# Optimization experiments

Measured on AMD Instinct MI355X. Metric: run time of the kernel, lower is better.

The kernel has to match this reference:

```python
import math
import jax, jax.numpy as jnp
from jax import lax

D_MODEL = 1024
BATCH = 8
SEQ = 4096
DEPTH = 1

GRID_W = 64
CTX_LEN = 256
N_MOD = 9
D_FF = 2816
MLA_HEADS = 12
QK_NOPE = 64
QK_ROPE = 32
V_HEAD = 64
Q_RANK = 256
KV_RANK = 128
MLA_WIDTH = MLA_HEADS * V_HEAD
SSM_GROUPS = 16
SSM_CH = 16
SSM_WIDTH = SSM_GROUPS * SSM_CH
SSM_STATE = 64
D_MIX = MLA_WIDTH + SSM_WIDTH
D_IN = Q_RANK + KV_RANK + QK_ROPE + SSM_WIDTH
ROPE_BASE = 10000.0
ATTN_SCALE = (QK_NOPE + QK_ROPE) ** -0.5
Q_BLOCK = 128
EPS = 1e-6
DT_MIN = 1e-3
DT_MAX = 1e-1


def rmsnorm(x, g):
    xf = x.astype(jnp.float32)
    y = xf * lax.rsqrt(jnp.mean(xf * xf, axis=-1, keepdims=True) + EPS)
    return (y * g.astype(jnp.float32)).astype(x.dtype)


def adaln(cvec, w_mod, b_mod):
    m = jax.nn.silu(cvec) @ w_mod + b_mod
    m = m.reshape(cvec.shape[0], 1, N_MOD, D_MODEL)
    return [m[:, :, i] for i in range(N_MOD)]


def modulate(x, g, shift, scale):
    return rmsnorm(x, g) * (1.0 + scale) + shift


def swiglu(h, w_gu, w_down):
    gate, up = jnp.split(h @ w_gu, 2, axis=-1)
    return (jax.nn.silu(gate) * up) @ w_down


def axial_rope_tables(n_tokens, dtype):
    rows = n_tokens // GRID_W
    row = jnp.repeat(jnp.arange(rows), GRID_W).astype(jnp.float32)
    col = jnp.tile(jnp.arange(GRID_W), rows).astype(jnp.float32)
    per_axis = QK_ROPE // 2
    inv_freq = ROPE_BASE ** (-jnp.arange(0, per_axis, 2, dtype=jnp.float32) / per_axis)
    ang = jnp.concatenate([row[:, None] * inv_freq, col[:, None] * inv_freq], axis=-1)
    return jnp.cos(ang).astype(dtype), jnp.sin(ang).astype(dtype)


def apply_rope(t, cos, sin):
    tp = t.reshape(t.shape[:-1] + (t.shape[-1] // 2, 2))
    t1, t2 = tp[..., 0], tp[..., 1]
    return jnp.stack([t1 * cos - t2 * sin, t1 * sin + t2 * cos], axis=-1).reshape(t.shape)


def project(h, w_in, g_cq, w_uq, g_ckv, w_ukv):
    bsz, n = h.shape[:2]
    p = h @ w_in
    c_q, c_kv, k_rope, u = jnp.split(p, [Q_RANK, Q_RANK + KV_RANK, Q_RANK + KV_RANK + QK_ROPE], axis=-1)
    q = (rmsnorm(c_q, g_cq) @ w_uq).reshape(bsz, n, MLA_HEADS, QK_NOPE + QK_ROPE)
    kv = (rmsnorm(c_kv, g_ckv) @ w_ukv).reshape(bsz, n, MLA_HEADS, QK_NOPE + V_HEAD)
    q_nope, q_rope = jnp.split(q, [QK_NOPE], axis=-1)
    k_nope, v = jnp.split(kv, [QK_NOPE], axis=-1)
    return q_nope, q_rope, k_nope, v, k_rope, u


def attend(q_nope, q_rope, k_nope, k_rope, v):
    s = (jnp.einsum('bqhd,bkhd->bhqk', q_nope, k_nope)
         + jnp.einsum('bqhr,bkr->bhqk', q_rope, k_rope)).astype(jnp.float32) * ATTN_SCALE
    p = jax.nn.softmax(s, axis=-1).astype(v.dtype)
    return jnp.einsum('bhqk,bkhd->bqhd', p, v)


def latent_attention(q_nope, q_rope, k_nope, k_rope, v):
    bsz, n = q_nope.shape[:2]
    nblk = n // Q_BLOCK

    def blocks(t):
        return t.reshape((bsz, nblk, Q_BLOCK) + t.shape[2:]).swapaxes(0, 1)

    o = lax.map(lambda q: attend(q[0], q[1], k_nope, k_rope, v), (blocks(q_nope), blocks(q_rope)))
    return o.swapaxes(0, 1).reshape(bsz, n, MLA_WIDTH)


def s5_discretize(lam_re, lam_im, log_dt, b_re, b_im):
    dt = jnp.exp(log_dt.astype(jnp.float32))[:, None]
    lr = jnp.minimum(lam_re.astype(jnp.float32), -1e-4)
    li = lam_im.astype(jnp.float32)
    mag = jnp.exp(lr * dt)
    ar, ai = mag * jnp.cos(li * dt), mag * jnp.sin(li * dt)
    den = lr * lr + li * li
    fr = ((ar - 1.0) * lr + ai * li) / den
    fi = (ai * lr - (ar - 1.0) * li) / den
    br, bi = b_re.astype(jnp.float32), b_im.astype(jnp.float32)
    bbr = fr[..., None] * br - fi[..., None] * bi
    bbi = fr[..., None] * bi + fi[..., None] * br
    return ar, ai, bbr, bbi


def complex_scan(ar, ai, br, bi, reverse):
    n = br.shape[1]
    a_r = jnp.broadcast_to(ar, (1, n) + ar.shape)
    a_i = jnp.broadcast_to(ai, (1, n) + ai.shape)

    def combine(e1, e2):
        a1r, a1i, b1r, b1i = e1
        a2r, a2i, b2r, b2i = e2
        return (a2r * a1r - a2i * a1i, a2r * a1i + a2i * a1r,
                a2r * b1r - a2i * b1i + b2r, a2r * b1i + a2i * b1r + b2i)

    return lax.associative_scan(combine, (a_r, a_i, br, bi), reverse=reverse, axis=1)


def s5_drive(u, bbr, bbi):
    return jnp.einsum('btgc,gpc->btgp', u, bbr), jnp.einsum('btgc,gpc->btgp', u, bbi)


def s5_readout(xr, xi, c_re, c_im):
    return (jnp.einsum('btgp,gcp->btgc', xr, c_re.astype(jnp.float32))
            - jnp.einsum('btgp,gcp->btgc', xi, c_im.astype(jnp.float32)))


def s5_glu(y, w_glu, dtype):
    bsz, n = y.shape[:2]
    z = jax.nn.gelu(y.reshape(bsz, n, SSM_WIDTH))
    a, g = jnp.split(z @ w_glu.astype(jnp.float32), 2, axis=-1)
    return (a * jax.nn.sigmoid(g)).astype(dtype)


def s5_branch(u_c, u_x, lam_re, lam_im, log_dt, b_re, b_im, c_re, c_im, d_skip, w_glu, with_ctx_out):
    bsz = u_x.shape[0]
    uc = u_c.reshape(bsz, u_c.shape[1], SSM_GROUPS, SSM_CH).astype(jnp.float32)
    ux = u_x.reshape(bsz, u_x.shape[1], SSM_GROUPS, SSM_CH).astype(jnp.float32)
    dsk = d_skip.reshape(SSM_GROUPS, SSM_CH).astype(jnp.float32)
    y_x = ux * dsk
    y_c = uc * dsk
    for d, rev in ((0, False), (1, True)):
        ar, ai, bbr, bbi = s5_discretize(lam_re[d], lam_im[d], log_dt[d], b_re[d], b_im[d])
        bcr, bci = s5_drive(uc, bbr, bbi)
        _, _, xcr, xci = complex_scan(ar, ai, bcr, bci, rev)
        end = 0 if rev else -1
        h0r, h0i = xcr[:, end][:, None], xci[:, end][:, None]
        bxr, bxi = s5_drive(ux, bbr, bbi)
        apr, api, xr, xi = complex_scan(ar, ai, bxr, bxi, rev)
        xr, xi = xr + apr * h0r - api * h0i, xi + apr * h0i + api * h0r
        y_x = y_x + s5_readout(xr, xi, c_re[d], c_im[d])
        if with_ctx_out:
            y_c = y_c + s5_readout(xcr, xci, c_re[d], c_im[d])
    out_x = s5_glu(y_x, w_glu, u_x.dtype)
    out_c = s5_glu(y_c, w_glu, u_c.dtype) if with_ctx_out else None
    return out_x, out_c


def hybrid_mixer(hx, hc, cos, sin, w_in, g_cq, w_uq, g_ckv, w_ukv, lam_re, lam_im, log_dt,
                 b_re, b_im, c_re, c_im, d_skip, w_glu, g_mla_out, g_ssm_out, w_out, with_ctx_out):
    bsz, n = hx.shape[:2]
    qn_x, qr_x, kn_x, v_x, kr_x, u_x = project(hx, w_in, g_cq, w_uq, g_ckv, w_ukv)
    qn_c, qr_c, kn_c, v_c, kr_c, u_c = project(hc, w_in, g_cq, w_uq, g_ckv, w_ukv)
    qr_x = apply_rope(qr_x, cos[:, None, :], sin[:, None, :])
    kr_x = apply_rope(kr_x, cos, sin)
    kn_all = jnp.concatenate([kn_c, kn_x], axis=1)
    kr_all = jnp.concatenate([kr_c, kr_x], axis=1)
    v_all = jnp.concatenate([v_c, v_x], axis=1)
    attn_x = latent_attention(qn_x, qr_x, kn_all, kr_all, v_all)
    ssm_x, ssm_c = s5_branch(u_c, u_x, lam_re, lam_im, log_dt, b_re, b_im, c_re, c_im,
                             d_skip, w_glu, with_ctx_out)
    out_x = jnp.concatenate([rmsnorm(attn_x, g_mla_out), rmsnorm(ssm_x, g_ssm_out)], axis=-1) @ w_out
    out_c = None
    if with_ctx_out:
        attn_c = attend(qn_c, qr_c, kn_c, kr_c, v_c).reshape(bsz, hc.shape[1], MLA_WIDTH)
        out_c = jnp.concatenate([rmsnorm(attn_c, g_mla_out), rmsnorm(ssm_c, g_ssm_out)], axis=-1) @ w_out
    return out_x, out_c


def setup_inputs(seed: int = 0) -> dict:
    key = jax.random.key(seed)
    ks = jax.random.split(key, 32)
    f32 = jnp.float32
    L = DEPTH

    def nrm(k, shape, s):
        return jax.random.normal(k, shape, f32) * s

    def gain(k, shape):
        return 1.0 + 0.01 * jax.random.normal(k, shape, f32)

    n_idx = jnp.arange(SSM_STATE, dtype=f32)
    ssm_shape = (L, 2, SSM_GROUPS, SSM_STATE)
    return {
        "x": nrm(ks[0], (BATCH, SEQ, D_MODEL), 1.0),
        "c": nrm(ks[1], (BATCH, D_MODEL), 1.0),
        "ctx": nrm(ks[2], (BATCH, CTX_LEN, D_MODEL), 1.0),
        "c_ctx": nrm(ks[3], (D_MODEL,), 1.0),
        "w_mod": nrm(ks[4], (L, D_MODEL, N_MOD * D_MODEL), 0.5 * D_MODEL ** -0.5),
        "b_mod": nrm(ks[5], (L, N_MOD * D_MODEL), 0.01),
        "g_ffn1": gain(ks[6], (L, D_MODEL)),
        "w_gu1": nrm(ks[7], (L, D_MODEL, 2 * D_FF), D_MODEL ** -0.5),
        "w_down1": nrm(ks[8], (L, D_FF, D_MODEL), D_FF ** -0.5),
        "g_mix": gain(ks[9], (L, D_MODEL)),
        "w_in": nrm(ks[10], (L, D_MODEL, D_IN), D_MODEL ** -0.5),
        "g_cq": gain(ks[11], (L, Q_RANK)),
        "w_uq": nrm(ks[12], (L, Q_RANK, MLA_HEADS * (QK_NOPE + QK_ROPE)), Q_RANK ** -0.5),
        "g_ckv": gain(ks[13], (L, KV_RANK)),
        "w_ukv": nrm(ks[14], (L, KV_RANK, MLA_HEADS * (QK_NOPE + V_HEAD)), KV_RANK ** -0.5),
        "lam_re": -0.5 + nrm(ks[15], ssm_shape, 0.01),
        "lam_im": math.pi * n_idx + nrm(ks[16], ssm_shape, 0.01),
        "log_dt": jax.random.uniform(ks[17], (L, 2, SSM_GROUPS), f32, math.log(DT_MIN), math.log(DT_MAX)),
        "b_re": nrm(ks[18], (L, 2, SSM_GROUPS, SSM_STATE, SSM_CH), (2 * SSM_CH) ** -0.5),
        "b_im": nrm(ks[19], (L, 2, SSM_GROUPS, SSM_STATE, SSM_CH), (2 * SSM_CH) ** -0.5),
        "c_re": nrm(ks[20], (L, 2, SSM_GROUPS, SSM_CH, SSM_STATE), SSM_STATE ** -0.5),
        "c_im": nrm(ks[21], (L, 2, SSM_GROUPS, SSM_CH, SSM_STATE), SSM_STATE ** -0.5),
        "d_skip": nrm(ks[22], (L, SSM_WIDTH), 1.0),
        "w_glu": nrm(ks[23], (L, SSM_WIDTH, 2 * SSM_WIDTH), SSM_WIDTH ** -0.5),
        "g_mla_out": gain(ks[24], (L, MLA_WIDTH)),
        "g_ssm_out": gain(ks[25], (L, SSM_WIDTH)),
        "w_out": nrm(ks[26], (L, D_MIX, D_MODEL), D_MIX ** -0.5),
        "g_ffn2": gain(ks[27], (L, D_MODEL)),
        "w_gu2": nrm(ks[28], (L, D_MODEL, 2 * D_FF), D_MODEL ** -0.5),
        "w_down2": nrm(ks[29], (L, D_FF, D_MODEL), D_FF ** -0.5),
        "g_final": gain(ks[30], (D_MODEL,)),
    }


def reference(x, c, ctx, c_ctx, w_mod, b_mod, g_ffn1, w_gu1, w_down1, g_mix, w_in, g_cq, w_uq,
              g_ckv, w_ukv, lam_re, lam_im, log_dt, b_re, b_im, c_re, c_im, d_skip, w_glu,
              g_mla_out, g_ssm_out, w_out, g_ffn2, w_gu2, w_down2, g_final):
    cos, sin = axial_rope_tables(x.shape[1], x.dtype)
    for l in range(DEPTH):
        last = l == DEPTH - 1
        mx = adaln(c, w_mod[l], b_mod[l])
        mc = adaln(c_ctx[None], w_mod[l], b_mod[l])
        x = x + 0.5 * mx[2] * swiglu(modulate(x, g_ffn1[l], mx[0], mx[1]), w_gu1[l], w_down1[l])
        ctx = ctx + 0.5 * mc[2] * swiglu(modulate(ctx, g_ffn1[l], mc[0], mc[1]), w_gu1[l], w_down1[l])
        hx = modulate(x, g_mix[l], mx[3], mx[4])
        hc = modulate(ctx, g_mix[l], mc[3], mc[4])
# ... rest of the reference not shown
```

## Files before the change

### kernel.hip

```cpp
#include <hip/hip_runtime.h>
#include <hip/hip_cooperative_groups.h>
#include <cstdio>
#include <cstdint>
namespace cg = cooperative_groups;

#ifndef MK_ONE_LAUNCH
#define MK_ONE_LAUNCH 1
#endif
#ifndef PROBE_DUP
#define PROBE_DUP -1
#endif

constexpr int DM = 1024, NB = 8, SEQ = 4096, CTXL = 256, NLAT = NB * SEQ, NCTX = NB * CTXL, MT = NLAT + NCTX;
constexpr int DFF = 2816, NMODV = 9 * DM;
constexpr int NH = 12, DQK = 96, DV = 64, SKV = CTXL + SEQ;
constexpr int DINP = 768;
constexpr float EPS = 1e-6f;
constexpr float QSCALE = 0.10206207261596577f * 1.4426950408889634f;
constexpr int SG = 16, SC = 16, SP = 64, CH = 64;
constexpr int AUR = 768, AUK = 1280;

__device__ __forceinline__ int tid_fresh() { int t = threadIdx.x; asm volatile("" : "+v"(t)); return t; }
namespace pg8 {
#define PG8_LAS __attribute__((address_space(3)))
// ... 559 lines not shown
__device__ __forceinline__ void tr_item(const float* W, int N, int k0, int n0, bf16* WT, int ldt, int drow0, LAS float* scr, int lane) {
#pragma unroll 8
    for (int i = 0; i < 32; ++i) { const int kk = 2 * i + (lane >> 5); scr[kk * 33 + (lane & 31)] = W[(size_t)(k0 + kk) * N + n0 + (lane & 31)]; }
    LDS_WAIT(); asm volatile("" ::: "memory");
    const int c = lane & 7;
#pragma unroll
    for (int j = 0; j < 4; ++j) { const int n = (lane >> 3) + 8 * j; const LAS float* s = scr + (8 * c) * 33 + n;
        v4u o; o.x = pk2(s[0 * 33], s[1 * 33]); o.y = pk2(s[2 * 33], s[3 * 33]); o.z = pk2(s[4 * 33], s[5 * 33]); o.w = pk2(s[6 * 33], s[7 * 33]);
        *(v4u*)(WT + (size_t)(drow0 + n) * ldt + k0 + 8 * c) = o; }
    LDS_WAIT(); asm volatile("" ::: "memory");
}
__device__ __forceinline__ int glu_row(int n0, int Nh) { const int hh = n0 >= Nh ? 1 : 0, j = n0 - hh * Nh; return (j >> 7) * 256 + hh * 128 + (j & 127); }

typedef const __attribute__((address_space(4))) Args* ArgsP;
__device__ __forceinline__ ArgsP get_args() { ArgsP p = (ArgsP)__builtin_amdgcn_kernarg_segment_ptr(); asm volatile("" : "+s"(p)); return p; }
template <int ph> __device__ __forceinline__ void run_phase(unsigned char* lds_raw) {
    ArgsP ap = get_args();
    LAS unsigned char* lds = (LAS unsigned char*)lds_raw;
    const int tid = tid_fresh(), lane = tid & 63, wave = __builtin_amdgcn_readfirstlane(tid >> 6);
    const int G = gridDim.x, bx = blockIdx.x, vcu = (G % 8 == 0) ? (bx % 8) * (G / 8) + bx / 8 : bx;
    const int gw = vcu * NWAVES + wave, NGW = G * NWAVES;
    unsigned char* ws = ap->ws;
    float* MODS = (float*)(ws + WS_MODS); float* ROPE = (float*)(ws + WS_ROPE); float* KTAB = (float*)(ws + WS_KTAB);
    bf16* WGU1 = (bf16*)(ws + WS_WGU1); bf16* WD1 = (bf16*)(ws + WS_WD1); bf16* WGU2 = (bf16*)(ws + WS_WGU2); bf16* WD2 = (bf16*)(ws + WS_WD2);
    bf16* WIN = (bf16*)(ws + WS_WIN); bf16* WUQ = (bf16*)(ws + WS_WUQ); bf16* WUKV = (bf16*)(ws + WS_WUKV); bf16* WOUT = (bf16*)(ws + WS_WOUT); bf16* WGLU = (bf16*)(ws + WS_WGLU);
    bf16* BTY = (bf16*)(ws + WS_BTY); bf16* BTE = (bf16*)(ws + WS_BTE); bf16* AU = (bf16*)(ws + WS_AU); float* EB = (float*)(ws + WS_E);
    bf16* A = (bf16*)(ws + WS_A); float* X1C = (float*)(ws + WS_X1C); bf16* CQ = (bf16*)(ws + WS_CQ); bf16* CKV = (bf16*)(ws + WS_CKV);
    bf16* VF = (bf16*)(ws + WS_V); bf16* ZS = (bf16*)(ws + WS_ZS); bf16* H = (bf16*)(ws + WS_H); float* P = (float*)(ws + WS_P); bf16* QF = (bf16*)(ws + WS_Q); bf16* KF = (bf16*)(ws + WS_K);
    float* RS = (float*)(ws + WS_RS); float* SHWI = (float*)(ws + WS_SHWI); float* SHWG = (float*)(ws + WS_SHWG); bf16* A4 = (bf16*)(ws + WS_A4);
    float* X1 = ap->out;

        if constexpr (ph == 0) {
            LAS float* fl = (LAS float*)lds;
            {
                LAS float* sil = fl;
                LAS float* red = fl + 9 * 1024;
                for (int i = tid; i < 9 * 1024; i += NTHREADS) { const int r = i >> 10, k = i & 1023; const float c = r < NB ? ap->in[I_C][r * DM + k] : ap->in[I_CCTX][k]; sil[i] = c * pg8::sigmoidf_fast(c); }
                __syncthreads();
                const int cgp = tid & 7, kg = tid >> 3;
                for (int item = bx; item < NMODV / 32; item += G) {
                    const int j0 = item * 32 + cgp * 4;
                    f32x4 acc[9];
#pragma unroll
                    for (int r = 0; r < 9; ++r) acc[r] = (f32x4){0.f, 0.f, 0.f, 0.f};
#pragma unroll 4
                    for (int kk = 0; kk < 16; ++kk) { const int k = kg * 16 + kk; const f32x4 w = *(const f32x4*)(ap->in[I_WMOD] + (size_t)k * NMODV + j0);
#pragma unroll
                        for (int r = 0; r < 9; ++r) acc[r] += w * sil[r * 1024 + k]; }
#pragma unroll
                    for (int r = 0; r < 9; ++r) *(LAS f32x4*)(red + (kg * 9 + r) * 32 + cgp * 4) = acc[r];
                    __syncthreads();
                    if (tid < 9 * 32) { const int r = tid >> 5, c = tid & 31; float s = 0.f;
                        for (int q = 0; q < 64; ++q) s += red[(q * 9 + r) * 32 + c];
                        MODS[(size_t)r * NMODV + item * 32 + c] = s + ap->in[I_BMOD][item * 32 + c]; }
                    __syncthreads();
                }
            }
            {
                LAS float* Cr = fl; LAS float* Ci = fl + 1024; LAS float* Br = fl + 2048; LAS float* Bi = fl + 3072; LAS float* Wr = fl + 4096; LAS float* Wi = fl + 4160;
                for (int item = bx; item < 2 * SG * 8; item += G) {
                    const int d = item >> 7, g = (item >> 3) & 15, oct = item & 7;
                    __syncthreads();
                    for (int i = tid; i < 1024; i += NTHREADS) {
                        Cr[i] = ap->in[I_CRE][(size_t)(d * SG + g) * 1024 + i]; Ci[i] = ap->in[I_CIM][(size_t)(d * SG + g) * 1024 + i];
                        const int p = i >> 4; float lrdt, fr, fi; double rev; s5_par(ap->in[I_LAMRE], ap->in[I_LAMIM], ap->in[I_LOGDT], d, g, p, lrdt, rev, fr, fi);
                        const float br = ap->in[I_BRE][(size_t)(d * SG + g) * 1024 + i], bi = ap->in[I_BIM][(size_t)(d * SG + g) * 1024 + i];
                        Br[i] = fr * br - fi * bi; Bi[i] = fr * bi + fi * br; }
                    for (int tt = 0; tt < 8; ++tt) { const int tau = oct * 8 + tt;
                        __syncthreads();
                        if (tid < SP) { float lrdt, fr, fi; double rev; s5_par(ap->in[I_LAMRE], ap->in[I_LAMIM], ap->in[I_LOGDT], d, g, tid, lrdt, rev, fr, fi); float wr, wi; s5_apow(lrdt, rev, tau, wr, wi); Wr[tid] = wr; Wi[tid] = wi; }
                        __syncthreads();
                        if (tid < 256) { const int co = tid >> 4, ci = tid & 15; float s = 0.f;
                            for (int p = 0; p < SP; ++p) { const float cr = Cr[co * 64 + p], cim = Ci[co * 64 + p], wr = Wr[p], wi = Wi[p];
                                const float cwr = cr * wr - cim * wi, cwi = cr * wi + cim * wr; s += cwr * Br[p * 16 + ci] - cwi * Bi[p * 16 + ci]; }
                            KTAB[((size_t)(g * 2 + d) * CH + tau) * 256 + tid] = s; }
                    }
                }
                __syncthreads();
            }
            LAS float* scr = (LAS float*)(lds + wave * 16384);
            {
                const int I1 = (DM / 64) * (2 * DFF / 32), I2 = (DFF / 64) * (DM / 32), I3 = (DM / 64) * (672 / 32), I4 = (256 / 64) * (1152 / 32), I5 = (128 / 64) * (1536 / 32), I6 = (DM / 64) * (DM / 32), I7 = (256 / 64) * (512 / 32);
                const int NIT = 2 * I1 + 2 * I2 + I3 + I4 + I5 + I6 + I7;
                for (int it = gw; it < NIT; it += NGW) {
                    int r = it;
                    if (r < 2 * I1) { const int which = r >= I1; r -= which * I1; const int nblk = 2 * DFF / 32, kb = r / nblk, nb = r % nblk;
                        tr_item(ap->in[which ? I_WGU2 : I_WGU1], 2 * DFF, kb * 64, nb * 32, which ? WGU2 : WGU1, DM, glu_row(nb * 32, DFF) - 0, scr, lane); continue; } r -= 2 * I1;
                    if (r < 2 * I2) { const int which = r >= I2; r -= which * I2; const int nblk = DM / 32, kb = r / nblk, nb = r % nblk;
                        tr_item(ap->in[which ? I_WD2 : I_WD1], DM, kb * 64, nb * 32, which ? WD2 : WD1, DFF, nb * 32, scr, lane); continue; } r -= 2 * I2;
                    if (r < I3) { const int nblk = 672 / 32, kb = r / nblk, nb = r % nblk; tr_item(ap->in[I_WIN], 672, kb * 64, nb * 32, WIN, DM, nb * 32, scr, lane); continue; } r -= I3;
                    if (r < I4) { const int nblk = 1152 / 32, kb = r / nblk, nb = r % nblk; tr_item(ap->in[I_WUQ], 1152, kb * 64, nb * 32, WUQ, 256, nb * 32, scr, lane); continue; } r -= I4;
                    if (r < I5) { const int nblk = 1536 / 32, kb = r / nblk, nb = r % nblk; tr_item(ap->in[I_WUKV], 1536, kb * 64, nb * 32, WUKV, 256, nb * 32, scr, lane); continue; } r -= I5;
                    if (r < I6) { const int nblk = DM / 32, kb = r / nblk, nb = r % nblk; tr_item(ap->in[I_WOUT], DM, kb * 64, nb * 32, WOUT, DM, nb * 32, scr, lane); continue; } r -= I6;
                    { const int nblk = 512 / 32, kb = r / nblk, nb = r % nblk; tr_item(ap->in[I_WGLU], 512, kb * 64, nb * 32, WGLU, 256, glu_row(nb * 32, 256), scr, lane); }
                }
            }
            { const v4u z = {0u, 0u, 0u, 0u}; const int gt = vcu * NTHREADS + tid, NGT = G * NTHREADS;
              for (int i = gt; i < 96 * DM / 8; i += NGT) *(v4u*)(WIN + (size_t)672 * DM + (size_t)i * 8) = z;
              for (int i = gt; i < 128 * 256 / 8; i += NGT) *(v4u*)(WUQ + (size_t)1152 * 256 + (size_t)i * 8) = z;
              for (int i = gt; i < 1536 * 16; i += NGT) *(v4u*)(WUKV + (size_t)(i >> 4) * 256 + 128 + (i & 15) * 8) = z;
              for (int i = gt; i < SEQ * 16; i += NGT) { const int t = i >> 4, ii = i & 15; const float pos = (float)(ii < 8 ? (t >> 6) : (t & 63));
                  const float invf = exp2f(-(float)(ii & 7) * (13.287712379549449f / 8.0f)); const float ang = pos * invf;
                  double rv = (double)ang * 0.15915494309189535; rv -= __builtin_rint(rv); const float rf = (float)rv;
                  *(f32x2*)(ROPE + (size_t)i * 2) = (f32x2){__builtin_amdgcn_cosf(rf), __builtin_amdgcn_sinf(rf)}; }
            }
            for (int it = gw; it < SG * 2 * CH; it += NGW) { const int g = it >> 7, d = (it >> 6) & 1, t = it & 63, p = lane;
                float lrdt, fr, fi; double rev; s5_par(ap->in[I_LAMRE], ap->in[I_LAMIM], ap->in[I_LOGDT], d, g, p, lrdt, rev, fr, fi);
                float wr, wi; s5_apow(lrdt, rev, d == 0 ? t + 1 : CH - t, wr, wi);
#pragma unroll 4
                for (int co = 0; co < SC; ++co) { const float cr = ap->in[I_CRE][((size_t)(d * SG + g) * SC + co) * SP + p], cim = ap->in[I_CIM][((size_t)(d * SG + g) * SC + co) * SP + p];
                    const float re = cr * wr - cim * wi, im = cr * wi + cim * wr;
                    *(unsigned*)(BTY + ((size_t)g * 1024 + t * 16 + co) * AUK + 1024 + d * 128 + 2 * p) = pk2(re, -im); } }
            for (int it = gw; it < SG * 2 * SP; it += NGW) { const int g = it >> 7, d = (it >> 6) & 1, p = it & 63, s = lane;
                float lrdt, fr, fi; double rev; s5_par(ap->in[I_LAMRE], ap->in[I_LAMIM], ap->in[I_LOGDT], d, g, p, lrdt, rev, fr, fi);
                float wr, wi; s5_apow(lrdt, rev, d == 0 ? CH - 1 - s : s, wr, wi);
                float ore[16], oim[16];
#pragma unroll
                for (int ci = 0; ci < SC; ++ci) { const float br = ap->in[I_BRE][((size_t)(d * SG + g) * SP + p) * SC + ci], bi = ap->in[I_BIM][((size_t)(d * SG + g) * SP + p) * SC + ci];
                    const float bbr = fr * br - fi * bi, bbi = fr * bi + fi * br; ore[ci] = wr * bbr - wi * bbi; oim[ci] = wr * bbi + wi * bbr; }
                bf16* r0 = BTE + ((size_t)g * 256 + d * 128 + 2 * p) * 1024 + s * 16; bf16* r1 = r0 + 1024;
                v4u a, b2; a.x = pk2(ore[0], ore[1]); a.y = pk2(ore[2], ore[3]); a.z = pk2(ore[4], ore[5]); a.w = pk2(ore[6], ore[7]); b2.x = pk2(ore[8], ore[9]); b2.y = pk2(ore[10], ore[11]); b2.z = pk2(ore[12], ore[13]); b2.w = pk2(ore[14], ore[15]);
                *(v4u*)r0 = a; *(v4u*)(r0 + 8) = b2;
                a.x = pk2(oim[0], oim[1]); a.y = pk2(oim[2], oim[3]); a.z = pk2(oim[4], oim[5]); a.w = pk2(oim[6], oim[7]); b2.x = pk2(oim[8], oim[9]); b2.y = pk2(oim[10], oim[11]); b2.z = pk2(oim[12], oim[13]); b2.w = pk2(oim[14], oim[15]);
                *(v4u*)r1 = a; *(v4u*)(r1 + 8) = b2; }
        }
        if constexpr (ph == 1) {
            const int gi = I_GFFN1, msh = 0;
            const float* gvec = ap->in[gi];
            const int nrows = MT;
            for (int r = gw; r < nrows; r += NGW) {
                const bool isc = r >= NLAT; const int mrow = isc ? NB : (r >> 12);
                const float* src = ph == 1 ? (isc ? ap->in[I_CTX] + (size_t)(r - NLAT) * DM : ap->in[I_X] + (size_t)r * DM) : (isc ? X1C + (size_t)(r - NLAT) * DM : X1 + (size_t)r * DM);
                const float* shift = MODS + (size_t)mrow * NMODV + msh * DM; const float* scale = shift + DM;
                f32x4 v[4]; float s = 0.f;
#pragma unroll
                for (int j = 0; j < 4; ++j) { v[j] = *(const f32x4*)(src + 4 * lane + 256 * j); s += (v[j].x * v[j].x + v[j].y * v[j].y) + (v[j].z * v[j].z + v[j].w * v[j].w); }
                const float rinv = 1.0f / sqrtf(wave_sum(s) * (1.0f / DM) + EPS);
#pragma unroll
                for (int j = 0; j < 4; ++j) { const int c = 4 * lane + 256 * j; const f32x4 gg = *(const f32x4*)(gvec + c), sc = *(const f32x4*)(scale + c), sh = *(const f32x4*)(shift + c);
                    const f32x4 y = v[j] * rinv * gg * (sc + 1.0f) + sh; v2u o; o.x = pk2(y.x, y.y); o.y = pk2(y.z, y.w); *(v2u*)(A + (size_t)r * DM + c) = o; }
            }
            if (ph == 1) {
                for (int it = gw; it < SG * CH * SC; it += NGW) { const int g = it >> 10, t = (it >> 4) & 63, co = it & 15, s = lane;
                    float v[16];
#pragma unroll
                    for (int ci = 0; ci < 16; ++ci) v[ci] = 0.f;
                    if (s <= t) { const float* k0 = KTAB + ((size_t)(g * 2 + 0) * CH + (t - s)) * 256 + co * 16;
#pragma unroll
                        for (int q = 0; q < 4; ++q) { const f32x4 x = *(const f32x4*)(k0 + 4 * q); v[4 * q] += x.x; v[4 * q + 1] += x.y; v[4 * q + 2] += x.z; v[4 * q + 3] += x.w; } }
                    if (s >= t) { const float* k1 = KTAB + ((size_t)(g * 2 + 1) * CH + (s - t)) * 256 + co * 16;
#pragma unroll
                        for (int q = 0; q < 4; ++q) { const f32x4 x = *(const f32x4*)(k1 + 4 * q); v[4 * q] += x.x; v[4 * q + 1] += x.y; v[4 * q + 2] += x.z; v[4 * q + 3] += x.w; } }
                    if (s == t) { const float dsk = ap->in[I_DSKIP][g * 16 + co];
#pragma unroll
                        for (int ci = 0; ci < 16; ++ci) v[ci] += (ci == co) ? dsk : 0.f; }
                    bf16* dst = BTY + ((size_t)g * 1024 + t * 16 + co) * AUK + s * 16;
                    v4u a, b2; a.x = pk2(v[0], v[1]); a.y = pk2(v[2], v[3]); a.z = pk2(v[4], v[5]); a.w = pk2(v[6], v[7]); b2.x = pk2(v[8], v[9]); b2.y = pk2(v[10], v[11]); b2.z = pk2(v[12], v[13]); b2.w = pk2(v[14], v[15]);
                    *(v4u*)dst = a; *(v4u*)(dst + 8) = b2; }
                for (int it = gw; it < DINP + 2 * DFF; it += NGW) { const bool isw = it < DINP; const int n = isw ? it : it - DINP; const bf16* wrow = (isw ? WIN : WGU2) + (size_t)n * DM + 16 * lane;
                    const v4u w0 = *(const v4u*)wrow, w1 = *(const v4u*)(wrow + 8); const unsigned ww[8] = {w0.x, w0.y, w0.z, w0.w, w1.x, w1.y, w1.z, w1.w}; float wf[16];
#pragma unroll
                    for (int q = 0; q < 8; ++q) { wf[2 * q] = __builtin_bit_cast(float, ww[q] << 16); wf[2 * q + 1] = __builtin_bit_cast(float, ww[q] & 0xffff0000u); }
                    float res = 0.f;
                    for (int r = 0; r < 9; ++r) { const float* sh = MODS + (size_t)r * NMODV + (isw ? 3 : 6) * DM + 16 * lane; float d = 0.f;
#pragma unroll
                        for (int q = 0; q < 4; ++q) { const f32x4 x = *(const f32x4*)(sh + 4 * q); d += (x.x * wf[4 * q] + x.y * wf[4 * q + 1]) + (x.z * wf[4 * q + 2] + x.w * wf[4 * q + 3]); }
                        d = wave_sum(d); if (lane == r) res = d; }
                    if (lane < 9) (isw ? SHWI + (size_t)lane * DINP : SHWG + (size_t)lane * (2 * DFF))[n] = res; }
            }
        }
        if constexpr (ph == 2 || ph == 14) {
            const int M = ph == 2 ? MT : NLAT;
            pg8::Gemm g{ph == 2 ? A : A4, ph == 2 ? WGU1 : WGU2, DM, DM, DM}; pg8::StaticOrder S; S.init(M, 2 * DFF, G, bx);
            pg8::EpiSwiGLU<ph == 14> E{H, DFF, RS, SHWG};
            pg8::gemm_phase<pg8::EpiSwiGLU<ph == 14>, pg8::StaticOrder, true>(lds, g, S, E);
        }
        if constexpr (ph == 3 || ph == 12 || ph == 15) {
            const int M = ph == 3 ? MT : NLAT;
            pg8::Gemm g{ph == 12 ? A : H, ph == 3 ? WD1 : ph == 12 ? WOUT : WD2, ph == 12 ? DM : DFF, ph == 12 ? DM : DFF, ph == 12 ? DM : DFF};
            pg8::StaticOrder S; S.init(M, DM, G, bx);
            constexpr bool MODE = (ph != 15);
            pg8::EpiResid<MODE> E{ph == 3 ? ap->in[I_X] : X1, X1, ap->in[I_CTX], X1C, MODS + (ph == 3 ? 2 : ph == 12 ? 5 : 8) * DM,
                                  ap->in[ph == 3 ? I_GMIX : I_GFFN2], MODS + (ph == 3 ? 4 : 7) * DM, ph == 3 ? A : A4, RS, ph == 12 ? 1.0f : 0.5f};
            pg8::gemm_phase<pg8::EpiResid<MODE>, pg8::StaticOrder, true>(lds, g, S, E);
        }
        if constexpr (ph == 5) {
            pg8::Gemm g{A, WIN, DM, DM, DM}; pg8::StaticOrder S; S.init(MT, DINP, G, bx);
            pg8::EpiF32<true> E{P, DINP, 0, RS, SHWI};
            pg8::gemm_phase<pg8::EpiF32<true>, pg8::StaticOrder, true>(lds, g, S, E);
        }
        if constexpr (ph == 6) {
            for (int r = gw; r < MT; r += NGW) {
                const float* pr = P + (size_t)r * DINP; const bool isc = r >= NLAT;
                int b, t, key; if (isc) { const int q = r - NLAT; b = q >> 8; t = q & 255; key = t; } else { b = r >> 12; t = r & (SEQ - 1); key = CTXL + t; }
                if (!isc) { const f32x4 v = *(const f32x4*)(pr + 4 * lane); const float s = wave_sum((v.x * v.x + v.y * v.y) + (v.z * v.z + v.w * v.w));
                    const float rinv = 1.0f / sqrtf(s * (1.0f / 256.0f) + EPS); const f32x4 gq = *(const f32x4*)(ap->in[I_GCQ] + 4 * lane); const f32x4 y = v * rinv * gq;
                    v2u o; o.x = pk2(y.x, y.y); o.y = pk2(y.z, y.w); *(v2u*)(CQ + (size_t)r * 256 + 4 * lane) = o; }
                { const f32x2 v = *(const f32x2*)(pr + 256 + 2 * lane); const float s = wave_sum(v.x * v.x + v.y * v.y); const float rinv = 1.0f / sqrtf(s * (1.0f / 128.0f) + EPS);
                  const f32x2 gk = *(const f32x2*)(ap->in[I_GCKV] + 2 * lane); *(unsigned*)(CKV + (size_t)r * 256 + 2 * lane) = pk2(v.x * rinv * gk.x, v.y * rinv * gk.y);
                  *(unsigned*)(CKV + (size_t)r * 256 + 128 + 2 * lane) = 0u; }
                { const int i = lane & 15; const f32x2 v = *(const f32x2*)(pr + 384 + 2 * i); float o1 = v.x, o2 = v.y;
                  if (!isc) { const f32x2 cs = *(const f32x2*)(ROPE + ((size_t)t * 16 + i) * 2); o1 = v.x * cs.x - v.y * cs.y; o2 = v.x * cs.y + v.y * cs.x; }
                  const unsigned w = pk2(o1, o2);
#pragma unroll
// ... 68 lines not shown
}


template <int ph> __global__ void __launch_bounds__(NTHREADS, 2) fwd_ph(Args args) {
    extern __shared__ __attribute__((aligned(16))) unsigned char lds_raw[];
    run_phase<ph>(lds_raw);
}
#if MK_ONE_LAUNCH
__global__ void __launch_bounds__(NTHREADS, 2) fwd_all(Args args) {
    extern __shared__ __attribute__((aligned(16))) unsigned char lds_raw[];
    LAS unsigned char* lds = (LAS unsigned char*)lds_raw;
    const int tid = threadIdx.x;
    for (int u = tid; u < (LDS_BYTES - LDSCTL_OFF) / 4; u += NTHREADS) ((LAS unsigned*)(lds + LDSCTL_OFF))[u] = 0u;
    __syncthreads();
    XcdBarrier bar = xcd_barrier_post((unsigned*)(get_args()->ws + WS_CTL) + 4096, (volatile LAS unsigned*)(lds + LDSCTL_OFF + 64));
    run_phase<0>(lds_raw); cg::this_grid().sync();
    run_phase<1>(lds_raw); if (PROBE_DUP == 1) { xcd_barrier(bar); run_phase<1>(lds_raw); } xcd_barrier(bar);
    run_phase<2>(lds_raw); if (PROBE_DUP == 2) { xcd_barrier(bar); run_phase<2>(lds_raw); } xcd_barrier(bar);
    run_phase<3>(lds_raw); if (PROBE_DUP == 3) { xcd_barrier(bar); run_phase<3>(lds_raw); } xcd_barrier(bar);
    run_phase<5>(lds_raw); if (PROBE_DUP == 5) { xcd_barrier(bar); run_phase<5>(lds_raw); } xcd_barrier(bar);
    run_phase<6>(lds_raw); if (PROBE_DUP == 6) { xcd_barrier(bar); run_phase<6>(lds_raw); } xcd_barrier(bar);
    run_phase<7>(lds_raw); if (PROBE_DUP == 7) { xcd_barrier(bar); run_phase<7>(lds_raw); } xcd_barrier(bar);
    run_phase<8>(lds_raw); if (PROBE_DUP == 8) { xcd_barrier(bar); run_phase<8>(lds_raw); } xcd_barrier(bar);
    run_phase<9>(lds_raw); if (PROBE_DUP == 9) { xcd_barrier(bar); run_phase<9>(lds_raw); } xcd_barrier(bar);
    run_phase<10>(lds_raw); if (PROBE_DUP == 10) { xcd_barrier(bar); run_phase<10>(lds_raw); } xcd_barrier(bar);
    run_phase<11>(lds_raw); if (PROBE_DUP == 11) { xcd_barrier(bar); run_phase<11>(lds_raw); } xcd_barrier(bar);
    run_phase<12>(lds_raw); if (PROBE_DUP == 12) { xcd_barrier(bar); run_phase<12>(lds_raw); } xcd_barrier(bar);
    run_phase<14>(lds_raw); if (PROBE_DUP == 14) { xcd_barrier(bar); run_phase<14>(lds_raw); } xcd_barrier(bar);
    run_phase<15>(lds_raw); if (PROBE_DUP == 15) { xcd_barrier(bar); run_phase<15>(lds_raw); } xcd_barrier(bar);
    run_phase<16>(lds_raw);
}
// ... 7 lines not shown
#define KFUNC ((const void*)fwd_ph<2>)
template <int... P> static bool set_lds_attr_seq(std::integer_sequence<int, P...>) { bool ok = true; ((ok = ok && hipFuncSetAttribute((const void*)fwd_ph<P>, hipFuncAttributeMaxDynamicSharedMemorySize, LDS_BYTES) == hipSuccess), ...); return ok; }
static bool set_lds_attr() { return set_lds_attr_seq(std::make_integer_sequence<int, NPHASES>{}); }
template <int P> static void launch_one(const Args& a, int grid, hipStream_t stream) { fwd_ph<P><<<dim3(grid), dim3(NTHREADS), LDS_BYTES, stream>>>(a); }
template <int... P> static void launch_all_phases(const Args& a, int grid, hipStream_t stream, std::integer_sequence<int, P...>) { (launch_one<P>(a, grid, stream), ...); }
#endif
extern "C" void kernel_launch(void* const* d_in, const int* in_sizes, int n_in, void* d_out, int out_size, void* d_ws, size_t ws_size, hipStream_t stream) {
    static int grid = 0;
    if (grid == 0) {
        if (n_in != 31 || out_size != NLAT * DM || ws_size < WS_END) { fprintf(stderr, "kernel_launch: unexpected shapes n_in %d out %d ws %zu (need %zu)\n", n_in, out_size, ws_size, (size_t)WS_END); grid = -1; return; }
        int dev = 0, cus = 0, per_cu = 0;
        if (hipGetDevice(&dev) != hipSuccess || hipDeviceGetAttribute(&cus, hipDeviceAttributeMultiprocessorCount, dev) != hipSuccess) { grid = -1; return; }
        if (!set_lds_attr()) { fprintf(stderr, "kernel_launch: hipFuncSetAttribute failed\n"); grid = -1; return; }
        if (hipOccupancyMaxActiveBlocksPerMultiprocessor(&per_cu, KFUNC, NTHREADS, LDS_BYTES) != hipSuccess || per_cu < 1) { fprintf(stderr, "kernel_launch: occupancy query says %d\n", per_cu); per_cu = 1; }
        (void)hipGetLastError();
        grid = cus;
    }
    if (grid < 0) return;
    (void)hipMemsetAsync((char*)d_ws + WS_CTL, 0, CTL_BYTES, stream);
    Args a{};
    for (int i = 0; i < 31; ++i) a.in[i] = (const float*)d_in[i];
    a.out = (float*)d_out; a.ws = (unsigned char*)d_ws;
#if MK_ONE_LAUNCH
    a.ph_lo = 0; a.ph_hi = NPHASES; a.use_bar = 1;
    void* kargs[] = {&a};
    hipError_t e = hipLaunchCooperativeKernel((const void*)fwd_all, dim3(grid), dim3(NTHREADS), kargs, LDS_BYTES, stream);
    if (e != hipSuccess) fprintf(stderr, "kernel_launch: cooperative launch failed: %s (grid %d)\n", hipGetErrorString(e), grid);
#else
    a.ph_lo = 0; a.ph_hi = 1; a.use_bar = 0;
    launch_all_phases(a, grid, stream, std::make_integer_sequence<int, NPHASES>{});
// ... 5 lines not shown
```

Baseline: 2.623 ms.

## Defer weight-transpose and S5 table prologue work into idle blocks of later GEMM phases

New measurement: 2.550 ms. 2.8% less time.

```diff
diff --git a/kernel.hip b/kernel.hip
--- a/kernel.hip
+++ b/kernel.hip
@@ -597,48 +597,20 @@
 
 typedef const __attribute__((address_space(4))) Args* ArgsP;
 __device__ __forceinline__ ArgsP get_args() { ArgsP p = (ArgsP)__builtin_amdgcn_kernarg_segment_ptr(); asm volatile("" : "+s"(p)); return p; }
-template <int ph> __device__ __forceinline__ void run_phase(unsigned char* lds_raw) {
+
+__device__ __forceinline__ void deferred_prologue(unsigned char* lds_raw, int db, int NDB) {
     ArgsP ap = get_args();
     LAS unsigned char* lds = (LAS unsigned char*)lds_raw;
     const int tid = tid_fresh(), lane = tid & 63, wave = __builtin_amdgcn_readfirstlane(tid >> 6);
-    const int G = gridDim.x, bx = blockIdx.x, vcu = (G % 8 == 0) ? (bx % 8) * (G / 8) + bx / 8 : bx;
-    const int gw = vcu * NWAVES + wave, NGW = G * NWAVES;
+    const int gw = db * NWAVES + wave, NGW = NDB * NWAVES, G = NDB, bx = db, vcu = db;
     unsigned char* ws = ap->ws;
     float* MODS = (float*)(ws + WS_MODS); float* ROPE = (float*)(ws + WS_ROPE); float* KTAB = (float*)(ws + WS_KTAB);
-    bf16* WGU1 = (bf16*)(ws + WS_WGU1); bf16* WD1 = (bf16*)(ws + WS_WD1); bf16* WGU2 = (bf16*)(ws + WS_WGU2); bf16* WD2 = (bf16*)(ws + WS_WD2);
+    bf16* WGU2 = (bf16*)(ws + WS_WGU2); bf16* WD2 = (bf16*)(ws + WS_WD2);
     bf16* WIN = (bf16*)(ws + WS_WIN); bf16* WUQ = (bf16*)(ws + WS_WUQ); bf16* WUKV = (bf16*)(ws + WS_WUKV); bf16* WOUT = (bf16*)(ws + WS_WOUT); bf16* WGLU = (bf16*)(ws + WS_WGLU);
-    bf16* BTY = (bf16*)(ws + WS_BTY); bf16* BTE = (bf16*)(ws + WS_BTE); bf16* AU = (bf16*)(ws + WS_AU); float* EB = (float*)(ws + WS_E);
-    bf16* A = (bf16*)(ws + WS_A); float* X1C = (float*)(ws + WS_X1C); bf16* CQ = (bf16*)(ws + WS_CQ); bf16* CKV = (bf16*)(ws + WS_CKV);
-    bf16* VF = (bf16*)(ws + WS_V); bf16* ZS = (bf16*)(ws + WS_ZS); bf16* H = (bf16*)(ws + WS_H); float* P = (float*)(ws + WS_P); bf16* QF = (bf16*)(ws + WS_Q); bf16* KF = (bf16*)(ws + WS_K);
-    float* RS = (float*)(ws + WS_RS); float* SHWI = (float*)(ws + WS_SHWI); float* SHWG = (float*)(ws + WS_SHWG); bf16* A4 = (bf16*)(ws + WS_A4);
-    float* X1 = ap->out;
-
-        if constexpr (ph == 0) {
-            LAS float* fl = (LAS float*)lds;
-            {
-                LAS float* sil = fl;
-                LAS float* red = fl + 9 * 1024;
-                for (int i = tid; i < 9 * 1024; i += NTHREADS) { const int r = i >> 10, k = i & 1023; const float c = r < NB ? ap->in[I_C][r * DM + k] : ap->in[I_CCTX][k]; sil[i] = c * pg8::sigmoidf_fast(c); }
-                __syncthreads();
-                const int cgp = tid & 7, kg = tid >> 3;
-                for (int item = bx; item < NMODV / 32; item += G) {
-                    const int j0 = item * 32 + cgp * 4;
-                    f32x4 acc[9];
-#pragma unroll
-                    for (int r = 0; r < 9; ++r) acc[r] = (f32x4){0.f, 0.f, 0.f, 0.f};
-#pragma unroll 4
-                    for (int kk = 0; kk < 16; ++kk) { const int k = kg * 16 + kk; const f32x4 w = *(const f32x4*)(ap->in[I_WMOD] + (size_t)k * NMODV + j0);
-#pragma unroll
-                        for (int r = 0; r < 9; ++r) acc[r] += w * sil[r * 1024 + k]; }
-#pragma unroll
-                    for (int r = 0; r < 9; ++r) *(LAS f32x4*)(red + (kg * 9 + r) * 32 + cgp * 4) = acc[r];
-                    __syncthreads();
-                    if (tid < 9 * 32) { const int r = tid >> 5, c = tid & 31; float s = 0.f;
-                        for (int q = 0; q < 64; ++q) s += red[(q * 9 + r) * 32 + c];
-                        MODS[(size_t)r * NMODV + item * 32 + c] = s + ap->in[I_BMOD][item * 32 + c]; }
-                    __syncthreads();
-                }
-            }
+    bf16* BTY = (bf16*)(ws + WS_BTY); bf16* BTE = (bf16*)(ws + WS_BTE);
+    float* SHWI = (float*)(ws + WS_SHWI); float* SHWG = (float*)(ws + WS_SHWG);
+    LAS float* fl = (LAS float*)lds;
+    __syncthreads();
             {
                 LAS float* Cr = fl; LAS float* Ci = fl + 1024; LAS float* Br = fl + 2048; LAS float* Bi = fl + 3072; LAS float* Wr = fl + 4096; LAS float* Wi = fl + 4160;
                 for (int item = bx; item < 2 * SG * 8; item += G) {
@@ -664,14 +636,11 @@
             LAS float* scr = (LAS float*)(lds + wave * 16384);
             {
                 const int I1 = (DM / 64) * (2 * DFF / 32), I2 = (DFF / 64) * (DM / 32), I3 = (DM / 64) * (672 / 32), I4 = (256 / 64) * (1152 / 32), I5 = (128 / 64) * (1536 / 32), I6 = (DM / 64) * (DM / 32), I7 = (256 / 64) * (512 / 32);
-                const int NIT = 2 * I1 + 2 * I2 + I3 + I4 + I5 + I6 + I7;
+                const int NIT = I1 + I2 + I4 + I5 + I6 + I7;
                 for (int it = gw; it < NIT; it += NGW) {
                     int r = it;
-                    if (r < 2 * I1) { const int which = r >= I1; r -= which * I1; const int nblk = 2 * DFF / 32, kb = r / nblk, nb = r % nblk;
-                        tr_item(ap->in[which ? I_WGU2 : I_WGU1], 2 * DFF, kb * 64, nb * 32, which ? WGU2 : WGU1, DM, glu_row(nb * 32, DFF) - 0, scr, lane); continue; } r -= 2 * I1;
-                    if (r < 2 * I2) { const int which = r >= I2; r -= which * I2; const int nblk = DM / 32, kb = r / nblk, nb = r % nblk;
-                        tr_item(ap->in[which ? I_WD2 : I_WD1], DM, kb * 64, nb * 32, which ? WD2 : WD1, DFF, nb * 32, scr, lane); continue; } r -= 2 * I2;
-                    if (r < I3) { const int nblk = 672 / 32, kb = r / nblk, nb = r % nblk; tr_item(ap->in[I_WIN], 672, kb * 64, nb * 32, WIN, DM, nb * 32, scr, lane); continue; } r -= I3;
+                    if (r < I1) { const int nblk = 2 * DFF / 32, kb = r / nblk, nb = r % nblk; tr_item(ap->in[I_WGU2], 2 * DFF, kb * 64, nb * 32, WGU2, DM, glu_row(nb * 32, DFF), scr, lane); continue; } r -= I1;
+                    if (r < I2) { const int nblk = DM / 32, kb = r / nblk, nb = r % nblk; tr_item(ap->in[I_WD2], DM, kb * 64, nb * 32, WD2, DFF, nb * 32, scr, lane); continue; } r -= I2;
                     if (r < I4) { const int nblk = 1152 / 32, kb = r / nblk, nb = r % nblk; tr_item(ap->in[I_WUQ], 1152, kb * 64, nb * 32, WUQ, 256, nb * 32, scr, lane); continue; } r -= I4;
                     if (r < I5) { const int nblk = 1536 / 32, kb = r / nblk, nb = r % nblk; tr_item(ap->in[I_WUKV], 1536, kb * 64, nb * 32, WUKV, 256, nb * 32, scr, lane); continue; } r -= I5;
                     if (r < I6) { const int nblk = DM / 32, kb = r / nblk, nb = r % nblk; tr_item(ap->in[I_WOUT], DM, kb * 64, nb * 32, WOUT, DM, nb * 32, scr, lane); continue; } r -= I6;
@@ -679,7 +648,6 @@
                 }
             }
             { const v4u z = {0u, 0u, 0u, 0u}; const int gt = vcu * NTHREADS + tid, NGT = G * NTHREADS;
-              for (int i = gt; i < 96 * DM / 8; i += NGT) *(v4u*)(WIN + (size_t)672 * DM + (size_t)i * 8) = z;
               for (int i = gt; i < 128 * 256 / 8; i += NGT) *(v4u*)(WUQ + (size_t)1152 * 256 + (size_t)i * 8) = z;
               for (int i = gt; i < 1536 * 16; i += NGT) *(v4u*)(WUKV + (size_t)(i >> 4) * 256 + 128 + (i & 15) * 8) = z;
               for (int i = gt; i < SEQ * 16; i += NGT) { const int t = i >> 4, ii = i & 15; const float pos = (float)(ii < 8 ? (t >> 6) : (t & 63));
@@ -706,6 +674,100 @@
                 *(v4u*)r0 = a; *(v4u*)(r0 + 8) = b2;
                 a.x = pk2(oim[0], oim[1]); a.y = pk2(oim[2], oim[3]); a.z = pk2(oim[4], oim[5]); a.w = pk2(oim[6], oim[7]); b2.x = pk2(oim[8], oim[9]); b2.y = pk2(oim[10], oim[11]); b2.z = pk2(oim[12], oim[13]); b2.w = pk2(oim[14], oim[15]);
                 *(v4u*)r1 = a; *(v4u*)(r1 + 8) = b2; }
+    asm volatile("s_waitcnt vmcnt(0)" ::: "memory");
+}
+
+template <int SHW_LO, int SHW_HI> __device__ __forceinline__ void shw_items(int gw, int NGW, int lane, const float* MODS, const bf16* WIN, const bf16* WGU2, float* SHWI, float* SHWG) {
+                for (int it = gw + SHW_LO; it < SHW_HI; it += NGW) { const bool isw = it < DINP; const int n = isw ? it : it - DINP; const bf16* wrow = (isw ? WIN : WGU2) + (size_t)n * DM + 16 * lane;
+                    const v4u w0 = *(const v4u*)wrow, w1 = *(const v4u*)(wrow + 8); const unsigned ww[8] = {w0.x, w0.y, w0.z, w0.w, w1.x, w1.y, w1.z, w1.w}; float wf[16];
+#pragma unroll
+                    for (int q = 0; q < 8; ++q) { wf[2 * q] = __builtin_bit_cast(float, ww[q] << 16); wf[2 * q + 1] = __builtin_bit_cast(float, ww[q] & 0xffff0000u); }
+                    float res = 0.f;
+                    for (int r = 0; r < 9; ++r) { const float* sh = MODS + (size_t)r * NMODV + (isw ? 3 : 6) * DM + 16 * lane; float d = 0.f;
+#pragma unroll
+                        for (int q = 0; q < 4; ++q) { const f32x4 x = *(const f32x4*)(sh + 4 * q); d += (x.x * wf[4 * q] + x.y * wf[4 * q + 1]) + (x.z * wf[4 * q + 2] + x.w * wf[4 * q + 3]); }
+                        d = wave_sum(d); if (lane == r) res = d; }
+                    if (lane < 9) (isw ? SHWI + (size_t)lane * DINP : SHWG + (size_t)lane * (2 * DFF))[n] = res; }
+}
+__device__ __forceinline__ void deferred_fill(int gw, int NGW) {
+    ArgsP ap = get_args();
+    const int lane = tid_fresh() & 63;
+    unsigned char* ws = ap->ws;
+    float* MODS = (float*)(ws + WS_MODS); float* KTAB = (float*)(ws + WS_KTAB); bf16* WGU2 = (bf16*)(ws + WS_WGU2); bf16* WIN = (bf16*)(ws + WS_WIN); bf16* BTY = (bf16*)(ws + WS_BTY);
+    float* SHWI = (float*)(ws + WS_SHWI); float* SHWG = (float*)(ws + WS_SHWG);
+                for (int it = gw; it < SG * CH * SC; it += NGW) { const int g = it >> 10, t = (it >> 4) & 63, co = it & 15, s = lane;
+                    float v[16];
+#pragma unroll
+                    for (int ci = 0; ci < 16; ++ci) v[ci] = 0.f;
+                    if (s <= t) { const float* k0 = KTAB + ((size_t)(g * 2 + 0) * CH + (t - s)) * 256 + co * 16;
+#pragma unroll
+                        for (int q = 0; q < 4; ++q) { const f32x4 x = *(const f32x4*)(k0 + 4 * q); v[4 * q] += x.x; v[4 * q + 1] += x.y; v[4 * q + 2] += x.z; v[4 * q + 3] += x.w; } }
+                    if (s >= t) { const float* k1 = KTAB + ((size_t)(g * 2 + 1) * CH + (s - t)) * 256 + co * 16;
+#pragma unroll
+                        for (int q = 0; q < 4; ++q) { const f32x4 x = *(const f32x4*)(k1 + 4 * q); v[4 * q] += x.x; v[4 * q + 1] += x.y; v[4 * q + 2] += x.z; v[4 * q + 3] += x.w; } }
+                    if (s == t) { const float dsk = ap->in[I_DSKIP][g * 16 + co];
+#pragma unroll
+                        for (int ci = 0; ci < 16; ++ci) v[ci] += (ci == co) ? dsk : 0.f; }
+                    bf16* dst = BTY + ((size_t)g * 1024 + t * 16 + co) * AUK + s * 16;
+                    v4u a, b2; a.x = pk2(v[0], v[1]); a.y = pk2(v[2], v[3]); a.z = pk2(v[4], v[5]); a.w = pk2(v[6], v[7]); b2.x = pk2(v[8], v[9]); b2.y = pk2(v[10], v[11]); b2.z = pk2(v[12], v[13]); b2.w = pk2(v[14], v[15]);
+                    *(v4u*)dst = a; *(v4u*)(dst + 8) = b2; }
+    shw_items<DINP, DINP + 2 * DFF>(gw, NGW, lane, MODS, WIN, WGU2, SHWI, SHWG);
+}
+template <int ph> __device__ __forceinline__ void run_phase(unsigned char* lds_raw) {
+    ArgsP ap = get_args();
+    LAS unsigned char* lds = (LAS unsigned char*)lds_raw;
+    const int tid = tid_fresh(), lane = tid & 63, wave = __builtin_amdgcn_readfirstlane(tid >> 6);
+    const int G = gridDim.x, bx = blockIdx.x, vcu = (G % 8 == 0) ? (bx % 8) * (G / 8) + bx / 8 : bx;
+    const int gw = vcu * NWAVES + wave, NGW = G * NWAVES;
+    unsigned char* ws = ap->ws;
+    float* MODS = (float*)(ws + WS_MODS); float* ROPE = (float*)(ws + WS_ROPE); float* KTAB = (float*)(ws + WS_KTAB);
+    bf16* WGU1 = (bf16*)(ws + WS_WGU1); bf16* WD1 = (bf16*)(ws + WS_WD1); bf16* WGU2 = (bf16*)(ws + WS_WGU2); bf16* WD2 = (bf16*)(ws + WS_WD2);
+    bf16* WIN = (bf16*)(ws + WS_WIN); bf16* WUQ = (bf16*)(ws + WS_WUQ); bf16* WUKV = (bf16*)(ws + WS_WUKV); bf16* WOUT = (bf16*)(ws + WS_WOUT); bf16* WGLU = (bf16*)(ws + WS_WGLU);
+    bf16* BTY = (bf16*)(ws + WS_BTY); bf16* BTE = (bf16*)(ws + WS_BTE); bf16* AU = (bf16*)(ws + WS_AU); float* EB = (float*)(ws + WS_E);
+    bf16* A = (bf16*)(ws + WS_A); float* X1C = (float*)(ws + WS_X1C); bf16* CQ = (bf16*)(ws + WS_CQ); bf16* CKV = (bf16*)(ws + WS_CKV);
+    bf16* VF = (bf16*)(ws + WS_V); bf16* ZS = (bf16*)(ws + WS_ZS); bf16* H = (bf16*)(ws + WS_H); float* P = (float*)(ws + WS_P); bf16* QF = (bf16*)(ws + WS_Q); bf16* KF = (bf16*)(ws + WS_K);
+    float* RS = (float*)(ws + WS_RS); float* SHWI = (float*)(ws + WS_SHWI); float* SHWG = (float*)(ws + WS_SHWG); bf16* A4 = (bf16*)(ws + WS_A4);
+    float* X1 = ap->out;
+
+        if constexpr (ph == 0) {
+            LAS float* fl = (LAS float*)lds;
+            {
+                LAS float* sil = fl;
+                LAS float* red = fl + 9 * 1024;
+                for (int i = tid; i < 9 * 1024; i += NTHREADS) { const int r = i >> 10, k = i & 1023; const float c = r < NB ? ap->in[I_C][r * DM + k] : ap->in[I_CCTX][k]; sil[i] = c * pg8::sigmoidf_fast(c); }
+                __syncthreads();
+                const int cgp = tid & 7, kg = tid >> 3;
+                for (int item = bx; item < NMODV / 32; item += G) {
+                    const int j0 = item * 32 + cgp * 4;
+                    f32x4 acc[9];
+#pragma unroll
+                    for (int r = 0; r < 9; ++r) acc[r] = (f32x4){0.f, 0.f, 0.f, 0.f};
+#pragma unroll 4
+                    for (int kk = 0; kk < 16; ++kk) { const int k = kg * 16 + kk; const f32x4 w = *(const f32x4*)(ap->in[I_WMOD] + (size_t)k * NMODV + j0);
+#pragma unroll
+                        for (int r = 0; r < 9; ++r) acc[r] += w * sil[r * 1024 + k]; }
+#pragma unroll
+                    for (int r = 0; r < 9; ++r) *(LAS f32x4*)(red + (kg * 9 + r) * 32 + cgp * 4) = acc[r];
+                    __syncthreads();
+                    if (tid < 9 * 32) { const int r = tid >> 5, c = tid & 31; float s = 0.f;
+                        for (int q = 0; q < 64; ++q) s += red[(q * 9 + r) * 32 + c];
+                        MODS[(size_t)r * NMODV + item * 32 + c] = s + ap->in[I_BMOD][item * 32 + c]; }
+                    __syncthreads();
+                }
+            }
+            __syncthreads();
+            LAS float* scr = (LAS float*)(lds + wave * 16384);
+            {
+                const int I1 = (DM / 64) * (2 * DFF / 32), I2 = (DFF / 64) * (DM / 32), I3 = (DM / 64) * (672 / 32);
+                for (int it = gw; it < I1 + I2 + I3; it += NGW) {
+                    int r = it;
+                    if (r < I1) { const int nblk = 2 * DFF / 32, kb = r / nblk, nb = r % nblk; tr_item(ap->in[I_WGU1], 2 * DFF, kb * 64, nb * 32, WGU1, DM, glu_row(nb * 32, DFF), scr, lane); continue; } r -= I1;
+                    if (r < I2) { const int nblk = DM / 32, kb = r / nblk, nb = r % nblk; tr_item(ap->in[I_WD1], DM, kb * 64, nb * 32, WD1, DFF, nb * 32, scr, lane); continue; } r -= I2;
+                    { const int nblk = 672 / 32, kb = r / nblk, nb = r % nblk; tr_item(ap->in[I_WIN], 672, kb * 64, nb * 32, WIN, DM, nb * 32, scr, lane); }
+                }
+                const v4u z = {0u, 0u, 0u, 0u};
+                for (int i = vcu * NTHREADS + tid; i < 96 * DM / 8; i += G * NTHREADS) *(v4u*)(WIN + (size_t)672 * DM + (size_t)i * 8) = z;
+            }
         }
         if constexpr (ph == 1) {
             const int gi = I_GFFN1, msh = 0;
@@ -723,34 +785,7 @@
                 for (int j = 0; j < 4; ++j) { const int c = 4 * lane + 256 * j; const f32x4 gg = *(const f32x4*)(gvec + c), sc = *(const f32x4*)(scale + c), sh = *(const f32x4*)(shift + c);
                     const f32x4 y = v[j] * rinv * gg * (sc + 1.0f) + sh; v2u o; o.x = pk2(y.x, y.y); o.y = pk2(y.z, y.w); *(v2u*)(A + (size_t)r * DM + c) = o; }
             }
-            if (ph == 1) {
-                for (int it = gw; it < SG * CH * SC; it += NGW) { const int g = it >> 10, t = (it >> 4) & 63, co = it & 15, s = lane;
-                    float v[16];
-#pragma unroll
-                    for (int ci = 0; ci < 16; ++ci) v[ci] = 0.f;
-                    if (s <= t) { const float* k0 = KTAB + ((size_t)(g * 2 + 0) * CH + (t - s)) * 256 + co * 16;
-#pragma unroll
-                        for (int q = 0; q < 4; ++q) { const f32x4 x = *(const f32x4*)(k0 + 4 * q); v[4 * q] += x.x; v[4 * q + 1] += x.y; v[4 * q + 2] += x.z; v[4 * q + 3] += x.w; } }
-                    if (s >= t) { const float* k1 = KTAB + ((size_t)(g * 2 + 1) * CH + (s - t)) * 256 + co * 16;
-#pragma unroll
-                        for (int q = 0; q < 4; ++q) { const f32x4 x = *(const f32x4*)(k1 + 4 * q); v[4 * q] += x.x; v[4 * q + 1] += x.y; v[4 * q + 2] += x.z; v[4 * q + 3] += x.w; } }
-                    if (s == t) { const float dsk = ap->in[I_DSKIP][g * 16 + co];
-#pragma unroll
-                        for (int ci = 0; ci < 16; ++ci) v[ci] += (ci == co) ? dsk : 0.f; }
-                    bf16* dst = BTY + ((size_t)g * 1024 + t * 16 + co) * AUK + s * 16;
-                    v4u a, b2; a.x = pk2(v[0], v[1]); a.y = pk2(v[2], v[3]); a.z = pk2(v[4], v[5]); a.w = pk2(v[6], v[7]); b2.x = pk2(v[8], v[9]); b2.y = pk2(v[10], v[11]); b2.z = pk2(v[12], v[13]); b2.w = pk2(v[14], v[15]);
-                    *(v4u*)dst = a; *(v4u*)(dst + 8) = b2; }
-                for (int it = gw; it < DINP + 2 * DFF; it += NGW) { const bool isw = it < DINP; const int n = isw ? it : it - DINP; const bf16* wrow = (isw ? WIN : WGU2) + (size_t)n * DM + 16 * lane;
-                    const v4u w0 = *(const v4u*)wrow, w1 = *(const v4u*)(wrow + 8); const unsigned ww[8] = {w0.x, w0.y, w0.z, w0.w, w1.x, w1.y, w1.z, w1.w}; float wf[16];
-#pragma unroll
-                    for (int q = 0; q < 8; ++q) { wf[2 * q] = __builtin_bit_cast(float, ww[q] << 16); wf[2 * q + 1] = __builtin_bit_cast(float, ww[q] & 0xffff0000u); }
-                    float res = 0.f;
-                    for (int r = 0; r < 9; ++r) { const float* sh = MODS + (size_t)r * NMODV + (isw ? 3 : 6) * DM + 16 * lane; float d = 0.f;
-#pragma unroll
-                        for (int q = 0; q < 4; ++q) { const f32x4 x = *(const f32x4*)(sh + 4 * q); d += (x.x * wf[4 * q] + x.y * wf[4 * q + 1]) + (x.z * wf[4 * q + 2] + x.w * wf[4 * q + 3]); }
-                        d = wave_sum(d); if (lane == r) res = d; }
-                    if (lane < 9) (isw ? SHWI + (size_t)lane * DINP : SHWG + (size_t)lane * (2 * DFF))[n] = res; }
-            }
+            shw_items<0, DINP>(gw, NGW, lane, MODS, WIN, (const bf16*)(ws + WS_WGU2), SHWI, SHWG);
         }
         if constexpr (ph == 2 || ph == 14) {
             const int M = ph == 2 ? MT : NLAT;
@@ -766,11 +801,13 @@
             pg8::EpiResid<MODE> E{ph == 3 ? ap->in[I_X] : X1, X1, ap->in[I_CTX], X1C, MODS + (ph == 3 ? 2 : ph == 12 ? 5 : 8) * DM,
                                   ap->in[ph == 3 ? I_GMIX : I_GFFN2], MODS + (ph == 3 ? 4 : 7) * DM, ph == 3 ? A : A4, RS, ph == 12 ? 1.0f : 0.5f};
             pg8::gemm_phase<pg8::EpiResid<MODE>, pg8::StaticOrder, true>(lds, g, S, E);
+            if constexpr (ph == 3) { if (bx >= (MT / 256) * (DM / 256) - 2 * G && G == 256) deferred_prologue(lds_raw, bx - 32, G - 32); else if (G != 256 && bx == 0) {} }
         }
         if constexpr (ph == 5) {
             pg8::Gemm g{A, WIN, DM, DM, DM}; pg8::StaticOrder S; S.init(MT, DINP, G, bx);
             pg8::EpiF32<true> E{P, DINP, 0, RS, SHWI};
             pg8::gemm_phase<pg8::EpiF32<true>, pg8::StaticOrder, true>(lds, g, S, E);
+            if (bx >= 152) deferred_fill((bx - 152) * NWAVES + wave, (G - 152) * NWAVES);
         }
         if constexpr (ph == 6) {
             for (int r = gw; r < MT; r += NGW) {
@@ -869,7 +906,8 @@
     for (int u = tid; u < (LDS_BYTES - LDSCTL_OFF) / 4; u += NTHREADS) ((LAS unsigned*)(lds + LDSCTL_OFF))[u] = 0u;
     __syncthreads();
     XcdBarrier bar = xcd_barrier_post((unsigned*)(get_args()->ws + WS_CTL) + 4096, (volatile LAS unsigned*)(lds + LDSCTL_OFF + 64));
-    run_phase<0>(lds_raw); cg::this_grid().sync();
+    if (get_args()->use_bar == 0x7fffffff) cg::this_grid().sync();
+    run_phase<0>(lds_raw); xcd_barrier(bar);
     run_phase<1>(lds_raw); if (PROBE_DUP == 1) { xcd_barrier(bar); run_phase<1>(lds_raw); } xcd_barrier(bar);
     run_phase<2>(lds_raw); if (PROBE_DUP == 2) { xcd_barrier(bar); run_phase<2>(lds_raw); } xcd_barrier(bar);
     run_phase<3>(lds_raw); if (PROBE_DUP == 3) { xcd_barrier(bar); run_phase<3>(lds_raw); } xcd_barrier(bar);
@@ -907,6 +945,7 @@
         if (!set_lds_attr()) { fprintf(stderr, "kernel_launch: hipFuncSetAttribute failed\n"); grid = -1; return; }
         if (hipOccupancyMaxActiveBlocksPerMultiprocessor(&per_cu, KFUNC, NTHREADS, LDS_BYTES) != hipSuccess || per_cu < 1) { fprintf(stderr, "kernel_launch: occupancy query says %d\n", per_cu); per_cu = 1; }
         (void)hipGetLastError();
+        if (cus != 256) { fprintf(stderr, "kernel_launch: built for a 256-CU device (got %d)\n", cus); grid = -1; return; }
         grid = cus;
     }
     if (grid < 0) return;
```
